# Kernel tuning notes

Hardware: AMD Instinct MI355X
Metric: run time of the kernel (lower is better)

The kernel has to match this reference:

```python
"""Hybrid post-norm (DeepNorm) decoder layer with parallel head groups.

Each layer applies three post-normalised sub-layers to the residual stream x:
  1. hybrid token mixer: one combined input projection D_MODEL -> 3072 columns, split into
     a Conformer convolution group (GLU -> causal depthwise conv width 31 -> LayerNorm -> swish)
     and a RetNet retention group (rotary q/k, multi-scale exponential decay, chunkwise-recurrent
     form, per-head GroupNorm, swish output gate); the two group outputs (512 + 512 channels) are
     concatenated and mapped by one output projection.
  2. cross-attention (4 heads) from every position into 256 memory tokens `mem`.
  3. dense squared-ReLU MLP (hidden 4 * D_MODEL).
  Residual rule for each sub-layer: x <- LayerNorm(alpha * x + f(x)), alpha = (2*DEPTH)^(1/4).
Inputs : x (BATCH, SEQ, D_MODEL), mem (BATCH, 256, D_MODEL), per-layer weights stacked on a
         leading DEPTH axis.
Output : (BATCH, SEQ, D_MODEL).
"""
import jax, jax.numpy as jnp
from jax import lax

D_MODEL = 1024
BATCH = 8
SEQ = 4096
DEPTH = 1

N_MEM = 256
CONV_WIDTH = D_MODEL // 2
CONV_KERNEL = 31
RET_WIDTH = D_MODEL - CONV_WIDTH
RET_HEADS = 4
RET_HEAD_DIM = RET_WIDTH // RET_HEADS
RET_CHUNK = 128
ROPE_BASE = 10000.0
IN_COLS = 2 * CONV_WIDTH + 4 * RET_WIDTH
SPLITS = (CONV_WIDTH, 2 * CONV_WIDTH, 2 * CONV_WIDTH + RET_WIDTH,
          2 * CONV_WIDTH + 2 * RET_WIDTH, 2 * CONV_WIDTH + 3 * RET_WIDTH)
XATTN_HEADS = 4
XATTN_HEAD_DIM = D_MODEL // XATTN_HEADS
D_FF = 4 * D_MODEL
LN_EPS = 1e-5
DN_ALPHA = (2.0 * DEPTH) ** 0.25
DN_BETA = (8.0 * DEPTH) ** -0.25


def layer_norm(x, g, b):
    xf = x.astype(jnp.float32)
    mu = jnp.mean(xf, axis=-1, keepdims=True)
    var = jnp.mean(jnp.square(xf - mu), axis=-1, keepdims=True)
    y = (xf - mu) * lax.rsqrt(var + LN_EPS)
    return (y * g.astype(jnp.float32) + b.astype(jnp.float32)).astype(x.dtype)


def rotary(t, pos):
    half = t.shape[-1] // 2
    inv = ROPE_BASE ** (-jnp.linspace(0.0, 1.0, half, dtype=jnp.float32))
    ang = pos[:, None] * inv[None, :]
    cos = jnp.cos(ang)[None, :, None, :].astype(t.dtype)
    sin = jnp.sin(ang)[None, :, None, :].astype(t.dtype)
    t1, t2 = t[..., :half], t[..., half:]
    return jnp.concatenate([t1 * cos - t2 * sin, t2 * cos + t1 * sin], axis=-1)


def retention_chunkwise(q, k, v):
    B, S, H, d = q.shape
    C = RET_CHUNK
    n_chunks = S // C
    log_g = jnp.log(1.0 - 2.0 ** (-5.0 - jnp.arange(H, dtype=jnp.float32)))
    idx = jnp.arange(C, dtype=jnp.float32)
    rel = idx[:, None] - idx[None, :]
    decay = jnp.where(rel >= 0, jnp.exp(log_g[:, None, None] * jnp.maximum(rel, 0.0)), 0.0)
    q_dec = jnp.exp(log_g[:, None] * (idx + 1.0))
    k_dec = jnp.exp(log_g[:, None] * (C - 1.0 - idx))
    chunk_dec = jnp.exp(log_g * C)

    def to_chunks(t):
        return t.reshape(B, n_chunks, C, H, d).transpose(1, 0, 3, 2, 4)

    def step(state, qkv):
        qc, kc, vc = qkv
        scores = jnp.einsum('bhnd,bhmd->bhnm', qc, kc) * decay[None]
        intra = jnp.einsum('bhnm,bhmd->bhnd', scores, vc)
        cross = jnp.einsum('bhnd,bhde->bhne', qc * q_dec[None, :, :, None], state)
        new_state = state * chunk_dec[None, :, None, None] + jnp.einsum(
            'bhmd,bhme->bhde', kc * k_dec[None, :, :, None], vc)
        return new_state, intra + cross

    state0 = jnp.zeros((B, H, d, d), jnp.float32)
    _, out = lax.scan(step, state0, (to_chunks(q), to_chunks(k), to_chunks(v)))
    return out.transpose(1, 0, 3, 2, 4).reshape(B, S, H, d)


def hybrid_mixer(x, w_in, conv_w, conv_b, conv_ln_g, conv_ln_b, ret_gn_g, ret_gn_b, w_out):
    B, S, _ = x.shape
    h = x @ w_in
    a, b, q, k, v, g = jnp.split(h, SPLITS, axis=-1)
    u = a * jax.nn.sigmoid(b)
    u = lax.conv_general_dilated(
        u, conv_w[:, None, :].astype(u.dtype), window_strides=(1,),
        padding=[(CONV_KERNEL - 1, 0)], dimension_numbers=('NWC', 'WIO', 'NWC'),
        feature_group_count=CONV_WIDTH) + conv_b
    conv_out = jax.nn.silu(layer_norm(u, conv_ln_g, conv_ln_b))
    pos = jnp.arange(S, dtype=jnp.float32)
    q = rotary(q.reshape(B, S, RET_HEADS, RET_HEAD_DIM), pos) * (RET_HEAD_DIM ** -0.5)
    k = rotary(k.reshape(B, S, RET_HEADS, RET_HEAD_DIM), pos)
    v = v.reshape(B, S, RET_HEADS, RET_HEAD_DIM)
    y = retention_chunkwise(q.astype(jnp.float32), k.astype(jnp.float32), v.astype(jnp.float32))
    mu = jnp.mean(y, axis=-1, keepdims=True)
    var = jnp.mean(jnp.square(y - mu), axis=-1, keepdims=True)
    y = ((y - mu) * lax.rsqrt(var + LN_EPS)).reshape(B, S, RET_WIDTH)
    y = y * ret_gn_g.astype(jnp.float32) + ret_gn_b.astype(jnp.float32)
    ret_out = jax.nn.silu(g) * y.astype(x.dtype)
    return jnp.concatenate([conv_out, ret_out], axis=-1) @ w_out


def memory_cross_attention(x, mem, w_xq, w_xk, w_xv, w_xo):
    B, S, D = x.shape
    M = mem.shape[1]
    q = (x @ w_xq).reshape(B, S, XATTN_HEADS, XATTN_HEAD_DIM)
    k = (mem @ w_xk).reshape(B, M, XATTN_HEADS, XATTN_HEAD_DIM)
    v = (mem @ w_xv).reshape(B, M, XATTN_HEADS, XATTN_HEAD_DIM)
    s = jnp.einsum('bshd,bmhd->bhsm', q, k).astype(jnp.float32) * (XATTN_HEAD_DIM ** -0.5)
    p = jax.nn.softmax(s, axis=-1).astype(x.dtype)
    o = jnp.einsum('bhsm,bmhd->bshd', p, v).reshape(B, S, D)
    return o @ w_xo


def squared_relu_mlp(x, w_up, w_down):
    return jnp.square(jax.nn.relu(x @ w_up)) @ w_down


def setup_inputs(seed: int = 0) -> dict:
    key = jax.random.key(seed)
    ks = jax.random.split(key, 22)
    f32 = jnp.float32
    L, D = DEPTH, D_MODEL

    def dense(k, shape, fan_in, scale=1.0):
        return jax.random.normal(k, shape, f32) * (scale * fan_in ** -0.5)

    def gain(k, shape):
        return 1.0 + 0.02 * jax.random.normal(k, shape, f32)

    def bias(k, shape):
        return 0.02 * jax.random.normal(k, shape, f32)

    return {
        'x': jax.random.normal(ks[0], (BATCH, SEQ, D), f32),
        'mem': jax.random.normal(ks[1], (BATCH, N_MEM, D), f32),
        'w_in': dense(ks[2], (L, D, IN_COLS), D),
        'conv_w': dense(ks[3], (L, CONV_KERNEL, CONV_WIDTH), CONV_KERNEL),
        'conv_b': bias(ks[4], (L, CONV_WIDTH)),
        'conv_ln_g': gain(ks[5], (L, CONV_WIDTH)),
        'conv_ln_b': bias(ks[6], (L, CONV_WIDTH)),
        'ret_gn_g': gain(ks[7], (L, RET_WIDTH)),
        'ret_gn_b': bias(ks[8], (L, RET_WIDTH)),
        'w_out': dense(ks[9], (L, D, D), D, DN_BETA),
        'ln1_g': gain(ks[10], (L, D)),
        'ln1_b': bias(ks[11], (L, D)),
        'w_xq': dense(ks[12], (L, D, D), D),
        'w_xk': dense(ks[13], (L, D, D), D),
        'w_xv': dense(ks[14], (L, D, D), D, DN_BETA),
        'w_xo': dense(ks[15], (L, D, D), D, DN_BETA),
        'ln2_g': gain(ks[16], (L, D)),
        'ln2_b': bias(ks[17], (L, D)),
        'w_up': dense(ks[18], (L, D, D_FF), D, DN_BETA),
        'w_down': dense(ks[19], (L, D_FF, D), D_FF, DN_BETA),
        'ln3_g': gain(ks[20], (L, D)),
        'ln3_b': bias(ks[21], (L, D)),
    }


def reference(x, mem, w_in, conv_w, conv_b, conv_ln_g, conv_ln_b, ret_gn_g, ret_gn_b, w_out,
              ln1_g, ln1_b, w_xq, w_xk, w_xv, w_xo, ln2_g, ln2_b, w_up, w_down, ln3_g, ln3_b):
    for l in range(DEPTH):
        mix = hybrid_mixer(x, w_in[l], conv_w[l], conv_b[l], conv_ln_g[l], conv_ln_b[l],
                           ret_gn_g[l], ret_gn_b[l], w_out[l])
        x = layer_norm(DN_ALPHA * x + mix, ln1_g[l], ln1_b[l])
        xa = memory_cross_attention(x, mem, w_xq[l], w_xk[l], w_xv[l], w_xo[l])
        x = layer_norm(DN_ALPHA * x + xa, ln2_g[l], ln2_b[l])
        ff = squared_relu_mlp(x, w_up[l], w_down[l])
        x = layer_norm(DN_ALPHA * x + ff, ln3_g[l], ln3_b[l])
    return x
```

## Files before the change

### kernel.hip

```cpp
#include <hip/hip_runtime.h>
#include <hip/hip_cooperative_groups.h>
#include <cstdio>
#include <cstdint>
namespace cg = cooperative_groups;
namespace pg8 {
#define PG8_LAS __attribute__((address_space(3)))
typedef unsigned short bf16_t;
typedef short bf16x8 __attribute__((ext_vector_type(8)));
typedef float f32x4 __attribute__((ext_vector_type(4)));
typedef unsigned u32x4 __attribute__((ext_vector_type(4)));
constexpr int BM = 256, BK = 64, HALF = 128, HTB = HALF * BK * 2  , STAGE_BYTES = 8 * HTB, NXCD = 8, WGM = 8;

__host__ __device__ __forceinline__ int lds_byte(int r, int c) { const int st = (r >> 4) * 2 + (c >> 5), rr = r & 15, cc = c & 31, ob = rr * 64 + cc * 2; return st * 1024 + (ob ^ (((ob >> 9) & 1) << 5)); }
__host__ __device__ __forceinline__ void stage_rc(int b, int& R, int& C) { const int st = b / 1024, sb = b % 1024, swz = sb ^ (((sb >> 9) & 1) << 5); R = (st >> 1) * 16 + swz / 64; C = (st & 1) * 32 + (swz % 64) / 2; }
__host__ __device__ __forceinline__ int perm32(int rho) { const int n = rho >> 4, i = rho & 15; return 8 * (i >> 2) + 4 * n + (i & 3); }

struct Unit { int pm, pn; };
struct Gemm { const bf16_t* A; const bf16_t* Bt; int M, N, K; };

struct StaticOrder {
    int nM, nN, nwg, G, c;
    __host__ __device__ void init(int M, int N, int G_, int c_) { nM = M / BM; nN = N / BM; nwg = nM * nN; G = G_; c = c_; }
    __host__ __device__ bool next(int i, Unit& u) const {
        const long L = (long)i * G + c; if (L >= nwg) return false;
// ... 37 lines not shown
                for (int bj = 0; bj < 2; ++bj) { f32x4 v0 = acc[ai][bj][m][0] + bv[bj][0], v1 = acc[ai][bj][m][1] + bv[bj][1];
                    if (ACT == 1) { f32x2 a = gelu_pk((f32x2){v0[0], v0[1]}), b = gelu_pk((f32x2){v0[2], v0[3]}), c = gelu_pk((f32x2){v1[0], v1[1]}), d = gelu_pk((f32x2){v1[2], v1[3]});
                        v0 = (f32x4){a.x, a.y, b.x, b.y}; v1 = (f32x4){c.x, c.y, d.x, d.y}; }
                    v0 = v0 * sc; v1 = v1 * sc; u32x4 w; w.x = cvt_pk_bf16(v0[0], v0[1]); w.y = cvt_pk_bf16(v0[2], v0[3]); w.z = cvt_pk_bf16(v1[0], v1[1]); w.w = cvt_pk_bf16(v1[2], v1[3]);
                    *(u32x4*)(rowp + bj * HALF) = w; } }
    }
};
template <int ACT  > struct EpiStoreBf16 {
    static constexpr bool PERM = true, AFTER_DRAIN = false;
    bf16_t* O; int ldc;
    __device__ __forceinline__ void operator()(const f32x4 (&acc)[2][2][4][2], const Unit& u, int wr, int wc, int fr, int fq) const {
        const int row0 = u.pm * BM + wr * 64 + fr; const int col0 = u.pn * BM + wc * 32 + 8 * fq;
#pragma unroll
        for (int ai = 0; ai < 2; ++ai)
#pragma unroll
            for (int m = 0; m < 4; ++m) { bf16_t* rowp = O + (size_t)(row0 + ai * HALF + m * 16) * ldc + col0;
#pragma unroll
                for (int bj = 0; bj < 2; ++bj) { f32x4 v0 = acc[ai][bj][m][0], v1 = acc[ai][bj][m][1];
                    if (ACT == 1) {
#pragma unroll
                        for (int e = 0; e < 4; ++e) { const float a = fmaxf(v0[e], 0.f), b = fmaxf(v1[e], 0.f); v0[e] = a * a; v1[e] = b * b; } }
                    u32x4 w; w.x = cvt_pk_bf16(v0[0], v0[1]); w.y = cvt_pk_bf16(v0[2], v0[3]); w.z = cvt_pk_bf16(v1[0], v1[1]); w.w = cvt_pk_bf16(v1[2], v1[3]);
                    *(u32x4*)(rowp + bj * HALF) = w; } }
    }
};
struct EpiResF32 {
    static constexpr bool PERM = false, AFTER_DRAIN = false;
    const float* base; float* out; int ldc; float alpha;
    __device__ __forceinline__ void operator()(const f32x4 (&acc)[2][2][4][2], const Unit& u, int wr, int wc, int fr, int fq) const {
        const int col0 = u.pn * BM + wc * 32 + 4 * fq;
#pragma unroll
        for (int ai = 0; ai < 2; ++ai)
#pragma unroll
            for (int m = 0; m < 4; ++m) { const size_t off = (size_t)(u.pm * BM + ai * HALF + wr * 64 + m * 16 + fr) * ldc + col0;
#pragma unroll
                for (int bj = 0; bj < 2; ++bj)
#pragma unroll
                    for (int n = 0; n < 2; ++n) { const f32x4 bs = *(const f32x4*)(base + off + bj * HALF + n * 16); const f32x4 o = bs * alpha + acc[ai][bj][m][n];
                        *(f32x4*)(out + off + bj * HALF + n * 16) = o; } }
    }
};
template <class Epi, class Sched, bool ALIGN_EPI = false, bool SP2 = false>
__device__ __forceinline__ void gemm_phase(PG8_LAS unsigned char* lds, const Gemm g, const Sched& S, const Epi& E) {
    const int tid = threadIdx.x, wid = __builtin_amdgcn_readfirstlane(tid >> 6), lane = tid & 63, wr = wid >> 2, wc = wid & 3, fr = lane & 15, fq = lane >> 4;
    const int K = g.K, nt = K / BK;
    unsigned voffA[2], voffB[2];
// ... 110 lines not shown
#undef PG8_BAR
#undef PG8_SCHED
}
}

constexpr int NB = 8, SEQ = 4096, DM = 1024, T = NB * SEQ, NMEM = 256, MEMT = NB * NMEM;
constexpr int CW = 512, CKW = 31, RH = 4, RD = 128, RC = 128, NCH = SEQ / RC, INC = 3072;
constexpr int COL_A = 0, COL_B = 512, COL_Q = 1024, COL_K = 1536, COL_V = 2048, COL_G = 2560;
constexpr int XH = 4, XD = 256, FF = 4096;
constexpr float LN_EPS = 1e-5f;
constexpr float DN_ALPHA = 1.189207115002721f;
constexpr int NPHASE = 14;

constexpr size_t MiB = 1u << 20;
constexpr size_t WS_ROPE = 2 * MiB;
constexpr size_t WS_WIN = 8 * MiB, WS_WOUT = 14 * MiB, WS_WXQ = 16 * MiB, WS_WXK = 18 * MiB, WS_WXV = 20 * MiB, WS_WXO = 22 * MiB, WS_WUP = 24 * MiB, WS_WDN = 32 * MiB;
constexpr size_t WS_MEMB = 40 * MiB, WS_KM = 44 * MiB, WS_VT = 48 * MiB;
constexpr size_t WS_XB = 64 * MiB;
constexpr size_t WS_CAT = 128 * MiB;
constexpr size_t WS_H = 192 * MiB;
constexpr size_t WS_KV = 384 * MiB;
constexpr size_t WS_SBF = 448 * MiB;
constexpr size_t WS_HID = 192 * MiB;
constexpr size_t WS_END = 480 * MiB;

constexpr int LDS_BYTES = 147456;
constexpr int NWAVES = 8;

#define GAS __attribute__((address_space(1)))
#define LAS __attribute__((address_space(3)))
typedef unsigned short bf16;
typedef unsigned v4u __attribute__((ext_vector_type(4)));
typedef unsigned v2u __attribute__((ext_vector_type(2)));
typedef float f32x4 __attribute__((ext_vector_type(4)));
typedef short bf16x8 __attribute__((ext_vector_type(8)));
typedef short s16x4 __attribute__((ext_vector_type(4)));
#define LDS_WAIT() asm volatile("s_waitcnt lgkmcnt(0)" ::: "memory")

__device__ __forceinline__ unsigned f2bf(float f) { unsigned u = __builtin_bit_cast(unsigned, f); return (u + 0x7fffu + ((u >> 16) & 1u)) >> 16; }
__device__ __forceinline__ unsigned pk2(float lo, float hi) { return f2bf(lo) | (f2bf(hi) << 16); }
__device__ __forceinline__ float bflo(unsigned w) { return __builtin_bit_cast(float, w << 16); }
__device__ __forceinline__ float bfhi(unsigned w) { return __builtin_bit_cast(float, w & 0xffff0000u); }
__device__ __forceinline__ float bf1(bf16 b) { return __builtin_bit_cast(float, (unsigned)b << 16); }
__device__ __forceinline__ float wave_sum(float v) {
#pragma unroll
    for (int o = 1; o < 64; o <<= 1) v += __shfl_xor(v, o);
    return v;
}
__device__ __forceinline__ float sigmoidf_(float v) { return 1.0f / (1.0f + __expf(-v)); }

static __device__ const float ROPE_INV[64] = {
1.000000000e+00f, 8.639884591e-01f, 7.464760542e-01f, 6.449466348e-01f, 5.572264791e-01f, 4.814372361e-01f, 4.159561992e-01f, 3.593813479e-01f, 3.105013072e-01f, 2.682695389e-01f, 2.317818105e-01f, 2.002568096e-01f, 1.730195731e-01f, 1.494868994e-01f, 1.291549653e-01f, 1.115883961e-01f, 9.641107172e-02f, 8.329805732e-02f, 7.196855545e-02f, 6.218000501e-02f, 5.372280627e-02f, 4.641588405e-02f, 4.010278732e-02f, 3.464834765e-02f, 2.993577160e-02f, 2.586415969e-02f, 2.234633639e-02f, 1.930697635e-02f, 1.668100432e-02f, 1.441219542e-02f, 1.245197095e-02f, 1.075835899e-02f, 9.295094758e-03f, 8.030855097e-03f, 6.938565988e-03f, 5.994841456e-03f, 5.179473665e-03f, 4.475004971e-03f, 3.866352839e-03f, 3.340484342e-03f, 2.886140021e-03f, 2.493591513e-03f, 2.154434333e-03f, 1.861406374e-03f, 1.608233550e-03f, 1.389495214e-03f, 1.200507861e-03f, 1.037224894e-03f, 8.961503627e-04f, 7.742635789e-04f, 6.689548027e-04f, 5.779691855e-04f, 4.993587499e-04f, 4.314401885e-04f, 3.727593576e-04f, 3.220597864e-04f, 2.782559022e-04f, 2.404099068e-04f, 2.077113895e-04f, 1.794602285e-04f, 1.550515735e-04f, 1.339627779e-04f, 1.157422885e-04f, 9.999999747e-05f };

struct Args {
    const float* in[22]; float* out; unsigned char* ws; int ph_lo, ph_hi;
};

__device__ __forceinline__ void p0_transpose_item(const float* W, int K, int N, bf16* WT, LAS float* scr, int item, int lane) {
    const int nblk = N / 32, kb = item / nblk, nb = item % nblk, k0 = 64 * kb, n0 = 32 * nb;
#pragma unroll 8
    for (int i = 0; i < 32; ++i) { const int kk = 2 * i + (lane >> 5); scr[kk * 33 + (lane & 31)] = W[(size_t)(k0 + kk) * N + n0 + (lane & 31)]; }
    LDS_WAIT(); asm volatile("" ::: "memory");
    const int c = lane & 7;
#pragma unroll
    for (int j = 0; j < 4; ++j) { const int n = (lane >> 3) + 8 * j; const LAS float* s = scr + (8 * c) * 33 + n;
        v4u o; o.x = pk2(s[0 * 33], s[1 * 33]); o.y = pk2(s[2 * 33], s[3 * 33]); o.z = pk2(s[4 * 33], s[5 * 33]); o.w = pk2(s[6 * 33], s[7 * 33]);
        *(v4u*)(WT + (size_t)(n0 + n) * K + k0 + 8 * c) = o; }
    LDS_WAIT(); asm volatile("" ::: "memory");
}
__device__ __forceinline__ void cvt_rows(const float* src, bf16* dst, int n8, int gt, int NT) {
    for (int i = gt; i < n8; i += NT) {
        const f32x4 a = *(const f32x4*)(src + (size_t)i * 8), b = *(const f32x4*)(src + (size_t)i * 8 + 4);
        v4u o; o.x = pk2(a.x, a.y); o.y = pk2(a.z, a.w); o.z = pk2(b.x, b.y); o.w = pk2(b.z, b.w);
        *(v4u*)(dst + (size_t)i * 8) = o; }
}
__device__ __forceinline__ void p0_prologue(const Args& A, LAS unsigned char* lds, int vcu, int G, int tid, int wave, int lane) {
    unsigned char* ws = A.ws;
    LAS float* scr = (LAS float*)(lds + wave * 16384);
    const int gw = vcu * NWAVES + wave, NGW = G * NWAVES;
    constexpr int I_IN = 16 * 96, I_SQ = 16 * 32, I_UP = 16 * 128, I_DN = 64 * 32;
    constexpr int NITEMS = I_IN + 5 * I_SQ + I_UP + I_DN;
    for (int it = gw; it < NITEMS; it += NGW) {
        int r = it;
        if (r < I_IN) { p0_transpose_item(A.in[2], 1024, 3072, (bf16*)(ws + WS_WIN), scr, r, lane); continue; } r -= I_IN;
        if (r < I_SQ) { p0_transpose_item(A.in[9], 1024, 1024, (bf16*)(ws + WS_WOUT), scr, r, lane); continue; } r -= I_SQ;
        if (r < I_SQ) { p0_transpose_item(A.in[12], 1024, 1024, (bf16*)(ws + WS_WXQ), scr, r, lane); continue; } r -= I_SQ;
        if (r < I_SQ) { p0_transpose_item(A.in[13], 1024, 1024, (bf16*)(ws + WS_WXK), scr, r, lane); continue; } r -= I_SQ;
        if (r < I_SQ) { p0_transpose_item(A.in[14], 1024, 1024, (bf16*)(ws + WS_WXV), scr, r, lane); continue; } r -= I_SQ;
        if (r < I_SQ) { p0_transpose_item(A.in[15], 1024, 1024, (bf16*)(ws + WS_WXO), scr, r, lane); continue; } r -= I_SQ;
        if (r < I_UP) { p0_transpose_item(A.in[18], 1024, 4096, (bf16*)(ws + WS_WUP), scr, r, lane); continue; } r -= I_UP;
        p0_transpose_item(A.in[19], 4096, 1024, (bf16*)(ws + WS_WDN), scr, r, lane);
    }
    const int gt = vcu * 512 + tid, NT = G * 512;
    cvt_rows(A.in[0], (bf16*)(ws + WS_XB), T * DM / 8, gt, NT);
    cvt_rows(A.in[1], (bf16*)(ws + WS_MEMB), MEMT * DM / 8, gt, NT);
    float* cosT = (float*)(ws + WS_ROPE); float* sinT = cosT + SEQ * 64;
    for (int i = gt; i < SEQ * 64; i += NT) {
        const int pos = i >> 6, j = i & 63;
        const float ang = (float)pos * ROPE_INV[j];
        const double a = (double)ang; const double kq = rint(a * 0.63661977236758134308);
        const double r = a - kq * 1.57079632679489661923; const double r2 = r * r;
        double s = -2.5052108385441718775e-08; s = s * r2 + 2.7557319223985890653e-06; s = s * r2 - 1.9841269841269841270e-04; s = s * r2 + 8.3333333333333333333e-03; s = s * r2 - 1.6666666666666666667e-01; s = s * r2 * r + r;
        double c = 2.0876756987868098979e-09; c = c * r2 - 2.7557319223985890653e-07; c = c * r2 + 2.4801587301587301587e-05; c = c * r2 - 1.3888888888888888889e-03; c = c * r2 + 4.1666666666666666667e-02; c = c * r2 - 0.5; c = c * r2 + 1.0;
        const int q = ((int)kq) & 3;
        const double sv = (q == 0) ? s : (q == 1) ? c : (q == 2) ? -s : -c;
        const double cv = (q == 0) ? c : (q == 1) ? -s : (q == 2) ? -c : s;
        cosT[i] = (float)cv; sinT[i] = (float)sv;
// ... 3 lines not shown
__device__ __forceinline__ void ln_phase(float* io, const float* g, const float* b, bf16* ob, int vcu, int G, int wave, int lane) {
    const int gw = vcu * NWAVES + wave, NGW = G * NWAVES;
    f32x4 gv[4], bv[4];
#pragma unroll
    for (int j = 0; j < 4; ++j) { gv[j] = *(const f32x4*)(g + 4 * (lane + 64 * j)); bv[j] = *(const f32x4*)(b + 4 * (lane + 64 * j)); }
    for (int m = gw; m < T; m += NGW) {
        f32x4* xr = (f32x4*)(io + (size_t)m * DM) + lane;
        f32x4 v[4]; float s = 0.f;
#pragma unroll
        for (int j = 0; j < 4; ++j) { v[j] = xr[64 * j]; s += (v[j].x + v[j].y) + (v[j].z + v[j].w); }
        const float mean = wave_sum(s) * (1.f / DM); float s2 = 0.f;
#pragma unroll
        for (int j = 0; j < 4; ++j) { v[j] = v[j] - mean; s2 += (v[j].x * v[j].x + v[j].y * v[j].y) + (v[j].z * v[j].z + v[j].w * v[j].w); }
        const float rstd = 1.f / sqrtf(wave_sum(s2) * (1.f / DM) + LN_EPS);
#pragma unroll
        for (int j = 0; j < 4; ++j) { v[j] = v[j] * rstd * gv[j] + bv[j]; xr[64 * j] = v[j]; }
        if (ob) { unsigned long long* o8 = (unsigned long long*)(ob + (size_t)m * DM) + lane;
#pragma unroll
            for (int j = 0; j < 4; ++j) o8[64 * j] = (unsigned long long)pk2(v[j].x, v[j].y) | ((unsigned long long)pk2(v[j].z, v[j].w) << 32); }
    }
}

__device__ __forceinline__ void conv_phase(const Args& A, LAS unsigned char* lds, int vcu, int G, int tid, int wave, int lane) {
    const bf16* h = (const bf16*)(A.ws + WS_H); bf16* cat = (bf16*)(A.ws + WS_CAT);
    const float* conv_w = A.in[3]; const int c = tid;
    float w[CKW];
#pragma unroll
    for (int j = 0; j < CKW; ++j) w[j] = conv_w[j * CW + c];
    const float bias = A.in[4][c];
    LAS float* ybuf = (LAS float*)lds;
    f32x4 g0 = *(const f32x4*)(A.in[5] + 8 * lane), g1 = *(const f32x4*)(A.in[5] + 8 * lane + 4);
    f32x4 b0 = *(const f32x4*)(A.in[6] + 8 * lane), b1 = *(const f32x4*)(A.in[6] + 8 * lane + 4);
    for (int unit = vcu; unit < NB * (SEQ / 32); unit += G) {
        const int b = unit / (SEQ / 32), t0 = (unit % (SEQ / 32)) * 32;
        float u[62];
        const bf16* hp = h + ((long)b * SEQ + t0 - 30) * (long)INC + c;
#pragma unroll
        for (int i = 0; i < 62; ++i) {
            if (t0 - 30 + i >= 0) { const float a = bf1(hp[(long)i * INC + COL_A]), bb = bf1(hp[(long)i * INC + COL_B]); u[i] = a * sigmoidf_(bb); }
            else u[i] = 0.f;
        }
#pragma unroll
        for (int tt = 0; tt < 32; ++tt) { float y = bias;
#pragma unroll
            for (int j = 0; j < CKW; ++j) y += w[j] * u[tt + j];
            ybuf[tt * CW + c] = y; }
        __syncthreads();
#pragma unroll
        for (int k = 0; k < 4; ++k) { const int tt = 4 * wave + k;
            const LAS f32x4* yr = (const LAS f32x4*)(ybuf + tt * CW) + 2 * lane;
            f32x4 v0 = yr[0], v1 = yr[1];
            const float mean = wave_sum((v0.x + v0.y) + (v0.z + v0.w) + (v1.x + v1.y) + (v1.z + v1.w)) * (1.f / CW);
            v0 = v0 - mean; v1 = v1 - mean;
            const float var = wave_sum((v0.x * v0.x + v0.y * v0.y) + (v0.z * v0.z + v0.w * v0.w) + (v1.x * v1.x + v1.y * v1.y) + (v1.z * v1.z + v1.w * v1.w)) * (1.f / CW);
            const float rstd = 1.f / sqrtf(var + LN_EPS);
            v0 = v0 * rstd * g0 + b0; v1 = v1 * rstd * g1 + b1;
#pragma unroll
            for (int e = 0; e < 4; ++e) { v0[e] = v0[e] * sigmoidf_(v0[e]); v1[e] = v1[e] * sigmoidf_(v1[e]); }
            v4u o; o.x = pk2(v0.x, v0.y); o.y = pk2(v0.z, v0.w); o.z = pk2(v1.x, v1.y); o.w = pk2(v1.z, v1.w);
            *(v4u*)(cat + ((size_t)b * SEQ + t0 + tt) * DM + 8 * lane) = o; }
        __syncthreads();
    }
}

constexpr int RP = 136;
template <bool TRANSPOSED, bool KDEC>
__device__ __forceinline__ void stage_rot(const bf16* h, size_t row0, int col0, int pos0, const float* cosT, const float* sinT, float sc, float lg2, LAS bf16* dst, int tid) {
#pragma unroll
    for (int k = 0; k < 2; ++k) {
        const int item = tid + 512 * k; const int m = item & 127, i = item >> 7;
        const bf16* hp = h + (row0 + m) * INC + col0 + 8 * i;
        const v4u k1 = *(const v4u*)hp, k2 = *(const v4u*)(hp + 64);
        const float* cp = cosT + (size_t)(pos0 + m) * 64 + 8 * i; const float* sp = sinT + (size_t)(pos0 + m) * 64 + 8 * i;
        const f32x4 c0 = *(const f32x4*)cp, c1 = *(const f32x4*)(cp + 4), s0 = *(const f32x4*)sp, s1 = *(const f32x4*)(sp + 4);
        float a[8], bq[8], cs[8], sn[8];
        a[0] = bflo(k1.x); a[1] = bfhi(k1.x); a[2] = bflo(k1.y); a[3] = bfhi(k1.y); a[4] = bflo(k1.z); a[5] = bfhi(k1.z); a[6] = bflo(k1.w); a[7] = bfhi(k1.w);
        bq[0] = bflo(k2.x); bq[1] = bfhi(k2.x); bq[2] = bflo(k2.y); bq[3] = bfhi(k2.y); bq[4] = bflo(k2.z); bq[5] = bfhi(k2.z); bq[6] = bflo(k2.w); bq[7] = bfhi(k2.w);
        cs[0] = c0.x; cs[1] = c0.y; cs[2] = c0.z; cs[3] = c0.w; cs[4] = c1.x; cs[5] = c1.y; cs[6] = c1.z; cs[7] = c1.w;
        sn[0] = s0.x; sn[1] = s0.y; sn[2] = s0.z; sn[3] = s0.w; sn[4] = s1.x; sn[5] = s1.y; sn[6] = s1.z; sn[7] = s1.w;
        float scl = sc; if (KDEC) scl *= exp2f(lg2 * (float)(127 - m));
        float o1[8], o2[8];
#pragma unroll
        for (int j = 0; j < 8; ++j) { o1[j] = (a[j] * cs[j] - bq[j] * sn[j]) * scl; o2[j] = (bq[j] * cs[j] + a[j] * sn[j]) * scl; }
        if (TRANSPOSED) {
#pragma unroll
// ... 116 lines not shown
        for (int et = 0; et < 8; ++et) { yi[et] = yi[et] + yc[et] * qdec; s1 += (yi[et].x + yi[et].y) + (yi[et].z + yi[et].w); }
        s1 += __shfl_xor(s1, 16); s1 += __shfl_xor(s1, 32);
        const float mean = s1 * (1.f / RD); float s2 = 0.f;
#pragma unroll
        for (int et = 0; et < 8; ++et) { yi[et] = yi[et] - mean; s2 += (yi[et].x * yi[et].x + yi[et].y * yi[et].y) + (yi[et].z * yi[et].z + yi[et].w * yi[et].w); }
        s2 += __shfl_xor(s2, 16); s2 += __shfl_xor(s2, 32);
        const float rstd = 1.f / sqrtf(s2 * (1.f / RD) + LN_EPS);
        const size_t row = row0 + n;
#pragma unroll
        for (int et = 0; et < 8; ++et) { const int e = 16 * et + 4 * fq;
            const f32x4 gg = *(const f32x4*)(gng + hd * RD + e), gb = *(const f32x4*)(gnb + hd * RD + e);
            const v2u gw = *(const v2u*)(h + row * INC + COL_G + hd * RD + e);
            const float g0 = bflo(gw.x), g1 = bfhi(gw.x), g2 = bflo(gw.y), g3 = bfhi(gw.y);
            f32x4 o = yi[et] * rstd * gg + gb;
            o.x *= g0 * sigmoidf_(g0); o.y *= g1 * sigmoidf_(g1); o.z *= g2 * sigmoidf_(g2); o.w *= g3 * sigmoidf_(g3);
            v2u w; w.x = pk2(o.x, o.y); w.y = pk2(o.z, o.w);
            *(v2u*)(cat + row * DM + CW + hd * RD + e) = w; }
        __syncthreads();
    }
}

constexpr int XP = 264;
__device__ __forceinline__ void xattn_phase(const Args& A, LAS unsigned char* lds, int vcu, int G, int tid, int wave, int lane) {
    bf16* QO = (bf16*)(A.ws + WS_CAT); const bf16* KM = (const bf16*)(A.ws + WS_KM); const bf16* VTm = (const bf16*)(A.ws + WS_VT);
    LAS bf16* L = (LAS bf16*)lds;
    const int fr = lane & 15, fq = lane >> 4;
    constexpr float SC = 0.0625f * 1.4426950408889634f;
    for (int unit = vcu; unit < NB * XH * (SEQ / 128); unit += G) {
        const int qb = unit % (SEQ / 128), hd = (unit / (SEQ / 128)) % XH, b = unit / ((SEQ / 128) * XH);
#pragma unroll
        for (int k = 0; k < 16; ++k) { const int item = tid + 512 * k; const int m = item >> 5, i = item & 31;
            *(LAS v4u*)(L + m * XP + 8 * i) = *(const v4u*)(KM + ((size_t)b * NMEM + m) * DM + hd * XD + 8 * i); }
        const size_t row = (size_t)b * SEQ + qb * 128 + 16 * wave + fr;
        bf16x8 qf[8];
#pragma unroll
        for (int kd = 0; kd < 8; ++kd) qf[kd] = *(const bf16x8*)(QO + row * DM + hd * XD + 8 * fq + 32 * kd);
        __syncthreads();
        f32x4 s[16];
#pragma unroll
        for (int mt = 0; mt < 16; ++mt) { s[mt] = (f32x4){0.f, 0.f, 0.f, 0.f};
#pragma unroll
            for (int kd = 0; kd < 8; ++kd) { const bf16x8 kf = *(const LAS bf16x8*)(L + (16 * mt + fr) * XP + 8 * fq + 32 * kd);
                s[mt] = __builtin_amdgcn_mfma_f32_16x16x32_bf16(kf, qf[kd], s[mt], 0, 0, 0); } }
        float mx = -3.0e38f;
#pragma unroll
        for (int mt = 0; mt < 16; ++mt) mx = fmaxf(mx, fmaxf(fmaxf(s[mt].x, s[mt].y), fmaxf(s[mt].z, s[mt].w)));
        mx = fmaxf(mx, __shfl_xor(mx, 16)); mx = fmaxf(mx, __shfl_xor(mx, 32));
// ... 3 lines not shown
#pragma unroll
            for (int r = 0; r < 4; ++r) p[r] = exp2f((s[mt][r] - mx) * SC);
            sum += (p.x + p.y) + (p.z + p.w); pk[mt].x = pk2(p.x, p.y); pk[mt].y = pk2(p.z, p.w); }
        sum += __shfl_xor(sum, 16); sum += __shfl_xor(sum, 32);
        const float inv = 1.0f / sum;
        __syncthreads();
#pragma unroll
        for (int k = 0; k < 16; ++k) { const int item = tid + 512 * k; const int d = item >> 5, i = item & 31;
            *(LAS v4u*)(L + d * XP + 8 * i) = *(const v4u*)(VTm + ((size_t)hd * XD + d) * MEMT + b * NMEM + 8 * i); }
        __syncthreads();
        f32x4 o[16];
#pragma unroll
        for (int dt = 0; dt < 16; ++dt) o[dt] = (f32x4){0.f, 0.f, 0.f, 0.f};
#pragma unroll
        for (int kt = 0; kt < 8; ++kt) {
            const bf16x8 pf = __builtin_bit_cast(bf16x8, (v4u){pk[2 * kt].x, pk[2 * kt].y, pk[2 * kt + 1].x, pk[2 * kt + 1].y});
#pragma unroll
            for (int dt = 0; dt < 16; ++dt) { const LAS bf16* vp = L + (16 * dt + fr) * XP + 32 * kt + 4 * fq;
                const v2u v0 = *(const LAS v2u*)vp, v1 = *(const LAS v2u*)(vp + 16);
                const bf16x8 vf = __builtin_bit_cast(bf16x8, (v4u){v0.x, v0.y, v1.x, v1.y});
                o[dt] = __builtin_amdgcn_mfma_f32_16x16x32_bf16(vf, pf, o[dt], 0, 0, 0); } }
#pragma unroll
        for (int dt = 0; dt < 16; ++dt) { const f32x4 v = o[dt] * inv; v2u w; w.x = pk2(v.x, v.y); w.y = pk2(v.z, v.w);
            *(v2u*)(QO + row * DM + hd * XD + 16 * dt + 4 * fq) = w; }
        __syncthreads();
    }
}

#define XB_TMO      128
#define XB_XCNT(j)  (256  + 64 * (j))
#define XB_XSUB(j)  (1280 + 64 * (j))
#define XB_XGEN(j)  (2304 + 64 * (j))
#define XB_TOP      3328
#define XB_TOPGEN   3392
#define XCD_BAR_WORDS 3456
#define XB_SPIN_CAP (1u << 18)

__device__ __forceinline__ unsigned xb_ld(unsigned* p)              { return __hip_atomic_load(p, __ATOMIC_RELAXED, __HIP_MEMORY_SCOPE_AGENT); }
__device__ __forceinline__ unsigned xb_add(unsigned* p, unsigned v) { return __hip_atomic_fetch_add(p, v, __ATOMIC_RELAXED, __HIP_MEMORY_SCOPE_AGENT); }
__device__ __forceinline__ unsigned xb_xcc_id() { return (unsigned)__builtin_amdgcn_s_getreg((3 << 11) | 20) & 0xFu; }
#define XB_SPIN(cond, bar) do { unsigned _sp = 0; while (cond) { __builtin_amdgcn_s_sleep(1); \
    if ((++_sp & 255u) == 0u) { if (xb_ld(&(bar)[XB_TMO])) break; if (_sp > XB_SPIN_CAP) { atomicAdd(&(bar)[XB_TMO], 1u); break; } } } } while (0)

struct XcdBarrier {
    unsigned* bar; unsigned x;
    volatile LAS unsigned* st;
};
// ... 39 lines not shown
            asm volatile("s_waitcnt vmcnt(0)" ::: "memory");
        } else {
            XB_SPIN(xb_ld(&bar[XB_XGEN(b.x)]) == gen, bar);
            __builtin_amdgcn_fence(__ATOMIC_ACQUIRE, "agent");
            asm volatile("s_waitcnt vmcnt(0)" ::: "memory");
        }
    }
    __syncthreads();
}

__global__ void __launch_bounds__(NWAVES * 64, 2) fwd_megakernel(Args args) {
    extern __shared__ __attribute__((aligned(16))) unsigned char lds_raw[];
    LAS unsigned char* lds = (LAS unsigned char*)lds_raw;
    const int tid = threadIdx.x, lane = tid & 63, wave = __builtin_amdgcn_readfirstlane(tid >> 6);
    const int G = gridDim.x; const int bx = blockIdx.x; const int vcu = (G % 8 == 0) ? (bx % 8) * (G / 8) + bx / 8 : bx;
    unsigned char* ws = args.ws;
    const int lo = args.ph_lo, hi = args.ph_hi;
    cg::grid_group grid = cg::this_grid();
    if (lo > 1000) grid.sync();
    volatile LAS unsigned* xst = (volatile LAS unsigned*)(lds + LDS_BYTES - 64);
    if (tid < 2) xst[tid] = 0u;
    __syncthreads();
    const XcdBarrier xbar = xcd_barrier_post((unsigned*)ws, xst);
#define IN(k) (lo <= (k) && (k) < hi)
#define SEAM(k) do { if (IN(k) && IN((k) + 1)) xcd_barrier(xbar); } while (0)
    bf16* XB = (bf16*)(ws + WS_XB); bf16* CAT = (bf16*)(ws + WS_CAT); bf16* H = (bf16*)(ws + WS_H); bf16* HID = (bf16*)(ws + WS_HID);

    if (IN(0)) { p0_prologue(args, lds, vcu, G, tid, wave, lane); __syncthreads(); }
    SEAM(0);
    if (IN(1)) {
        { pg8::Gemm g{(const bf16*)(ws + WS_MEMB), (const bf16*)(ws + WS_WXK), MEMT, DM, DM}; pg8::StaticOrder S; S.init(MEMT, DM, G, bx);
          pg8::EpiStoreBf16<0> E{(bf16*)(ws + WS_KM), DM};
          pg8::gemm_phase<pg8::EpiStoreBf16<0>, pg8::StaticOrder, true, true>(lds, g, S, E); }
        { pg8::Gemm g{(const bf16*)(ws + WS_WXV), (const bf16*)(ws + WS_MEMB), DM, MEMT, DM}; pg8::StaticOrder S; S.init(DM, MEMT, G, (bx + G - 32) % G);
          pg8::EpiStoreBf16<0> E{(bf16*)(ws + WS_VT), MEMT};
          pg8::gemm_phase<pg8::EpiStoreBf16<0>, pg8::StaticOrder, true, true>(lds, g, S, E); }
        { pg8::Gemm g{XB, (const bf16*)(ws + WS_WIN), T, INC, DM}; pg8::StaticOrder S; S.init(T, INC, G, bx);
          pg8::EpiStoreBf16<0> E{H, INC};
          pg8::gemm_phase<pg8::EpiStoreBf16<0>, pg8::StaticOrder, true, true>(lds, g, S, E); }
    }
    SEAM(1);
    if (IN(2)) { conv_phase(args, lds, vcu, G, tid, wave, lane); ret_kv_phase(args, lds, vcu, G, tid, wave, lane); }
    SEAM(2);
    if (IN(3)) ret_scan_phase(args, vcu, G, tid);
    SEAM(3);
    if (IN(4)) ret_out_phase(args, lds, vcu, G, tid, wave, lane);
    SEAM(4);
    if (IN(5)) {
        pg8::Gemm g{CAT, (const bf16*)(ws + WS_WOUT), T, DM, DM}; pg8::StaticOrder S; S.init(T, DM, G, bx);
        pg8::EpiResF32 E{args.in[0], args.out, DM, DN_ALPHA};
        pg8::gemm_phase<pg8::EpiResF32, pg8::StaticOrder, true, true>(lds, g, S, E);
    }
    SEAM(5);
    if (IN(6)) ln_phase(args.out, args.in[10], args.in[11], XB, vcu, G, wave, lane);
    SEAM(6);
    if (IN(7)) {
        pg8::Gemm g{XB, (const bf16*)(ws + WS_WXQ), T, DM, DM}; pg8::StaticOrder S; S.init(T, DM, G, bx);
        pg8::EpiStoreBf16<0> E{CAT, DM};
        pg8::gemm_phase<pg8::EpiStoreBf16<0>, pg8::StaticOrder, true, true>(lds, g, S, E);
    }
    SEAM(7);
    if (IN(8)) xattn_phase(args, lds, vcu, G, tid, wave, lane);
    SEAM(8);
    if (IN(9)) {
        pg8::Gemm g{CAT, (const bf16*)(ws + WS_WXO), T, DM, DM}; pg8::StaticOrder S; S.init(T, DM, G, bx);
        pg8::EpiResF32 E{args.out, args.out, DM, DN_ALPHA};
        pg8::gemm_phase<pg8::EpiResF32, pg8::StaticOrder, true, true>(lds, g, S, E);
    }
    SEAM(9);
    if (IN(10)) ln_phase(args.out, args.in[16], args.in[17], XB, vcu, G, wave, lane);
    SEAM(10);
    if (IN(11)) {
        pg8::Gemm g{XB, (const bf16*)(ws + WS_WUP), T, FF, DM}; pg8::StaticOrder S; S.init(T, FF, G, bx);
        pg8::EpiStoreBf16<1> E{HID, FF};
        pg8::gemm_phase<pg8::EpiStoreBf16<1>, pg8::StaticOrder, true, true>(lds, g, S, E);
    }
    SEAM(11);
    if (IN(12)) {
        pg8::Gemm g{HID, (const bf16*)(ws + WS_WDN), T, DM, FF}; pg8::StaticOrder S; S.init(T, DM, G, bx);
        pg8::EpiResF32 E{args.out, args.out, DM, DN_ALPHA};
        pg8::gemm_phase<pg8::EpiResF32, pg8::StaticOrder, true, true>(lds, g, S, E);
    }
    SEAM(12);
    if (IN(13)) ln_phase(args.out, args.in[20], args.in[21], nullptr, vcu, G, wave, lane);
#undef IN
#undef SEAM
}

#ifndef MK_MULTI
#define MK_MULTI 0
#endif
extern "C" void kernel_launch(void* const* d_in, const int* in_sizes, int n_in, void* d_out, int out_size, void* d_ws, size_t ws_size, hipStream_t stream) {
    static int grid = 0;
    if (grid == 0) {
        if (n_in != 22 || out_size != T * DM || ws_size < WS_END) { fprintf(stderr, "kernel_launch: unexpected problem (n_in %d, out %d, ws %zu)\n", n_in, out_size, ws_size); grid = -1; return; }
        int dev = 0, cus = 0, per_cu = 0;
        if (hipGetDevice(&dev) != hipSuccess || hipDeviceGetAttribute(&cus, hipDeviceAttributeMultiprocessorCount, dev) != hipSuccess) { grid = -1; return; }
        if (hipFuncSetAttribute((const void*)fwd_megakernel, hipFuncAttributeMaxDynamicSharedMemorySize, LDS_BYTES) != hipSuccess) { fprintf(stderr, "kernel_launch: hipFuncSetAttribute failed\n"); grid = -1; return; }
        if (hipOccupancyMaxActiveBlocksPerMultiprocessor(&per_cu, (const void*)fwd_megakernel, NWAVES * 64, LDS_BYTES) != hipSuccess || per_cu < 1) { fprintf(stderr, "kernel_launch: occupancy query gave %d\n", per_cu); (void)hipGetLastError(); per_cu = 1; }
        grid = cus * (per_cu > 1 ? 1 : per_cu);
    }
    if (grid < 0) return;
    if (hipMemsetAsync(d_ws, 0, 16384, stream) != hipSuccess) { fprintf(stderr, "kernel_launch: memset failed\n"); return; }
    Args a{};
    for (int i = 0; i < 22; ++i) a.in[i] = (const float*)d_in[i];
    a.out = (float*)d_out; a.ws = (unsigned char*)d_ws;
#if MK_MULTI
// ... 14 lines not shown
```

Before: 1.660 ms.

## Fuse GLU into input-projection GEMM epilogue and prefetch conv inputs via LDS

Permutes the transposed w_in columns so each 256-wide output tile of the input-projection GEMM holds matching GLU value and gate halves. The epilogue then applies the sigmoid gate and writes a compact 512-channel buffer, instead of storing both halves to the 3072-wide H buffer for the conv phase to re-read and gate. The conv phase now loads this compact buffer with vectorised, register-prefetched loads staged through LDS, and the cross-attention output goes to XB so the output projection reads from there. Default-disabled probe macros are also added to repeat individual phases for timing. The cost is an extra 32 MiB workspace region and added complexity in the weight-permutation index mapping.

```diff
diff --git a/kernel.hip b/kernel.hip
--- a/kernel.hip
+++ b/kernel.hip
@@ -83,6 +83,34 @@
                         for (int e = 0; e < 4; ++e) { const float a = fmaxf(v0[e], 0.f), b = fmaxf(v1[e], 0.f); v0[e] = a * a; v1[e] = b * b; } }
                     u32x4 w; w.x = cvt_pk_bf16(v0[0], v0[1]); w.y = cvt_pk_bf16(v0[2], v0[3]); w.z = cvt_pk_bf16(v1[0], v1[1]); w.w = cvt_pk_bf16(v1[2], v1[3]);
                     *(u32x4*)(rowp + bj * HALF) = w; } }
+    }
+};
+struct EpiG1 {
+    static constexpr bool PERM = true, AFTER_DRAIN = false;
+    bf16_t* H; bf16_t* U;
+    __device__ __forceinline__ void operator()(const f32x4 (&acc)[2][2][4][2], const Unit& u, int wr, int wc, int fr, int fq) const {
+        const int row0 = u.pm * BM + wr * 64 + fr;
+        if (u.pn < 4) {
+            const int colu = u.pn * 128 + wc * 32 + 8 * fq;
+#pragma unroll
+            for (int ai = 0; ai < 2; ++ai)
+#pragma unroll
+                for (int m = 0; m < 4; ++m) { f32x4 v0 = acc[ai][0][m][0], v1 = acc[ai][0][m][1]; const f32x4 g0 = acc[ai][1][m][0], g1 = acc[ai][1][m][1];
+#pragma unroll
+                    for (int e = 0; e < 4; ++e) { v0[e] *= __builtin_amdgcn_rcpf(1.0f + __expf(-g0[e])); v1[e] *= __builtin_amdgcn_rcpf(1.0f + __expf(-g1[e])); }
+                    u32x4 w; w.x = cvt_pk_bf16(v0[0], v0[1]); w.y = cvt_pk_bf16(v0[2], v0[3]); w.z = cvt_pk_bf16(v1[0], v1[1]); w.w = cvt_pk_bf16(v1[2], v1[3]);
+                    *(u32x4*)(U + (size_t)(row0 + ai * HALF + m * 16) * 512 + colu) = w; }
+        } else {
+            const int col0 = u.pn * BM + wc * 32 + 8 * fq;
+#pragma unroll
+            for (int ai = 0; ai < 2; ++ai)
+#pragma unroll
+                for (int m = 0; m < 4; ++m) { bf16_t* rowp = H + (size_t)(row0 + ai * HALF + m * 16) * 3072 + col0;
+#pragma unroll
+                    for (int bj = 0; bj < 2; ++bj) { const f32x4 v0 = acc[ai][bj][m][0], v1 = acc[ai][bj][m][1];
+                        u32x4 w; w.x = cvt_pk_bf16(v0[0], v0[1]); w.y = cvt_pk_bf16(v0[2], v0[3]); w.z = cvt_pk_bf16(v1[0], v1[1]); w.w = cvt_pk_bf16(v1[2], v1[3]);
+                        *(u32x4*)(rowp + bj * HALF) = w; } }
+        }
     }
 };
 struct EpiResF32 {
@@ -239,7 +267,8 @@
 constexpr size_t WS_KV = 384 * MiB;
 constexpr size_t WS_SBF = 448 * MiB;
 constexpr size_t WS_HID = 192 * MiB;
-constexpr size_t WS_END = 480 * MiB;
+constexpr size_t WS_U = 480 * MiB;
+constexpr size_t WS_END = 512 * MiB;
 
 constexpr int LDS_BYTES = 147456;
 constexpr int NWAVES = 8;
@@ -273,8 +302,10 @@
     const float* in[22]; float* out; unsigned char* ws; int ph_lo, ph_hi;
 };
 
+template <bool GLU = false>
 __device__ __forceinline__ void p0_transpose_item(const float* W, int K, int N, bf16* WT, LAS float* scr, int item, int lane) {
     const int nblk = N / 32, kb = item / nblk, nb = item % nblk, k0 = 64 * kb, n0 = 32 * nb;
+    const int r0 = !GLU ? n0 : (n0 < 512) ? (n0 >> 7) * 256 + (n0 & 127) : (n0 < 1024) ? ((n0 - 512) >> 7) * 256 + 128 + (n0 & 127) : n0;
 #pragma unroll 8
     for (int i = 0; i < 32; ++i) { const int kk = 2 * i + (lane >> 5); scr[kk * 33 + (lane & 31)] = W[(size_t)(k0 + kk) * N + n0 + (lane & 31)]; }
     LDS_WAIT(); asm volatile("" ::: "memory");
@@ -282,7 +313,7 @@
 #pragma unroll
     for (int j = 0; j < 4; ++j) { const int n = (lane >> 3) + 8 * j; const LAS float* s = scr + (8 * c) * 33 + n;
         v4u o; o.x = pk2(s[0 * 33], s[1 * 33]); o.y = pk2(s[2 * 33], s[3 * 33]); o.z = pk2(s[4 * 33], s[5 * 33]); o.w = pk2(s[6 * 33], s[7 * 33]);
-        *(v4u*)(WT + (size_t)(n0 + n) * K + k0 + 8 * c) = o; }
+        *(v4u*)(WT + (size_t)(r0 + n) * K + k0 + 8 * c) = o; }
     LDS_WAIT(); asm volatile("" ::: "memory");
 }
 __device__ __forceinline__ void cvt_rows(const float* src, bf16* dst, int n8, int gt, int NT) {
@@ -299,7 +330,7 @@
     constexpr int NITEMS = I_IN + 5 * I_SQ + I_UP + I_DN;
     for (int it = gw; it < NITEMS; it += NGW) {
         int r = it;
-        if (r < I_IN) { p0_transpose_item(A.in[2], 1024, 3072, (bf16*)(ws + WS_WIN), scr, r, lane); continue; } r -= I_IN;
+        if (r < I_IN) { p0_transpose_item<true>(A.in[2], 1024, 3072, (bf16*)(ws + WS_WIN), scr, r, lane); continue; } r -= I_IN;
         if (r < I_SQ) { p0_transpose_item(A.in[9], 1024, 1024, (bf16*)(ws + WS_WOUT), scr, r, lane); continue; } r -= I_SQ;
         if (r < I_SQ) { p0_transpose_item(A.in[12], 1024, 1024, (bf16*)(ws + WS_WXQ), scr, r, lane); continue; } r -= I_SQ;
         if (r < I_SQ) { p0_transpose_item(A.in[13], 1024, 1024, (bf16*)(ws + WS_WXK), scr, r, lane); continue; } r -= I_SQ;
@@ -349,24 +380,32 @@
 }
 
 __device__ __forceinline__ void conv_phase(const Args& A, LAS unsigned char* lds, int vcu, int G, int tid, int wave, int lane) {
-    const bf16* h = (const bf16*)(A.ws + WS_H); bf16* cat = (bf16*)(A.ws + WS_CAT);
+    const bf16* U = (const bf16*)(A.ws + WS_U); bf16* cat = (bf16*)(A.ws + WS_CAT);
     const float* conv_w = A.in[3]; const int c = tid;
     float w[CKW];
 #pragma unroll
     for (int j = 0; j < CKW; ++j) w[j] = conv_w[j * CW + c];
     const float bias = A.in[4][c];
-    LAS float* ybuf = (LAS float*)lds;
-    f32x4 g0 = *(const f32x4*)(A.in[5] + 8 * lane), g1 = *(const f32x4*)(A.in[5] + 8 * lane + 4);
-    f32x4 b0 = *(const f32x4*)(A.in[6] + 8 * lane), b1 = *(const f32x4*)(A.in[6] + 8 * lane + 4);
-    for (int unit = vcu; unit < NB * (SEQ / 32); unit += G) {
+    LAS bf16* ubuf = (LAS bf16*)lds;
+    LAS float* ybuf = (LAS float*)(lds + 63488);
+    const f32x4 g0 = *(const f32x4*)(A.in[5] + 8 * lane), g1 = *(const f32x4*)(A.in[5] + 8 * lane + 4);
+    const f32x4 b0 = *(const f32x4*)(A.in[6] + 8 * lane), b1 = *(const f32x4*)(A.in[6] + 8 * lane + 4);
+    constexpr int NU = NB * (SEQ / 32);
+    v4u pre[8];
+#define CONV_PREFETCH(unit_) do { const int b_ = (unit_) / (SEQ / 32), t0_ = ((unit_) % (SEQ / 32)) * 32; \
+        _Pragma("unroll") for (int k = 0; k < 8; ++k) { const int p = tid + 512 * k; const int row = p >> 6, ch = p & 63; const int t = t0_ - 30 + row; \
+            if (p < 62 * 64 && t >= 0) pre[k] = *(const v4u*)(U + ((size_t)b_ * SEQ + t) * CW + 8 * ch); else pre[k] = (v4u){0u, 0u, 0u, 0u}; } } while (0)
+    int unit = vcu;
+    if (unit < NU) CONV_PREFETCH(unit);
+    for (; unit < NU; unit += G) {
         const int b = unit / (SEQ / 32), t0 = (unit % (SEQ / 32)) * 32;
+#pragma unroll
+        for (int k = 0; k < 8; ++k) { const int p = tid + 512 * k; if (p < 62 * 64) *(LAS v4u*)(ubuf + 8 * p) = pre[k]; }
+        __syncthreads();
         float u[62];
-        const bf16* hp = h + ((long)b * SEQ + t0 - 30) * (long)INC + c;
-#pragma unroll
-        for (int i = 0; i < 62; ++i) {
-            if (t0 - 30 + i >= 0) { const float a = bf1(hp[(long)i * INC + COL_A]), bb = bf1(hp[(long)i * INC + COL_B]); u[i] = a * sigmoidf_(bb); }
-            else u[i] = 0.f;
-        }
+#pragma unroll
+        for (int i = 0; i < 62; ++i) u[i] = bf1(ubuf[i * CW + c]);
+        if (unit + G < NU) CONV_PREFETCH(unit + G);
 #pragma unroll
         for (int tt = 0; tt < 32; ++tt) { float y = bias;
 #pragma unroll
@@ -386,8 +425,9 @@
             for (int e = 0; e < 4; ++e) { v0[e] = v0[e] * sigmoidf_(v0[e]); v1[e] = v1[e] * sigmoidf_(v1[e]); }
             v4u o; o.x = pk2(v0.x, v0.y); o.y = pk2(v0.z, v0.w); o.z = pk2(v1.x, v1.y); o.w = pk2(v1.z, v1.w);
             *(v4u*)(cat + ((size_t)b * SEQ + t0 + tt) * DM + 8 * lane) = o; }
-        __syncthreads();
-    }
+    }
+#undef CONV_PREFETCH
+    __syncthreads();
 }
 
 constexpr int RP = 136;
@@ -550,7 +590,7 @@
 
 constexpr int XP = 264;
 __device__ __forceinline__ void xattn_phase(const Args& A, LAS unsigned char* lds, int vcu, int G, int tid, int wave, int lane) {
-    bf16* QO = (bf16*)(A.ws + WS_CAT); const bf16* KM = (const bf16*)(A.ws + WS_KM); const bf16* VTm = (const bf16*)(A.ws + WS_VT);
+    const bf16* QO = (const bf16*)(A.ws + WS_CAT); bf16* OB = (bf16*)(A.ws + WS_XB); const bf16* KM = (const bf16*)(A.ws + WS_KM); const bf16* VTm = (const bf16*)(A.ws + WS_VT);
     LAS bf16* L = (LAS bf16*)lds;
     const int fr = lane & 15, fq = lane >> 4;
     constexpr float SC = 0.0625f * 1.4426950408889634f;
@@ -600,7 +640,7 @@
                 o[dt] = __builtin_amdgcn_mfma_f32_16x16x32_bf16(vf, pf, o[dt], 0, 0, 0); } }
 #pragma unroll
         for (int dt = 0; dt < 16; ++dt) { const f32x4 v = o[dt] * inv; v2u w; w.x = pk2(v.x, v.y); w.y = pk2(v.z, v.w);
-            *(v2u*)(QO + row * DM + hd * XD + 16 * dt + 4 * fq) = w; }
+            *(v2u*)(OB + row * DM + hd * XD + 16 * dt + 4 * fq) = w; }
         __syncthreads();
     }
 }
@@ -686,11 +726,18 @@
     if (tid < 2) xst[tid] = 0u;
     __syncthreads();
     const XcdBarrier xbar = xcd_barrier_post((unsigned*)ws, xst);
+#ifndef PROBE_K
+#define PROBE_K -1
+#endif
+#ifndef PROBE_NBAR
+#define PROBE_NBAR 0
+#endif
+#define REPS(k) (((k) == PROBE_K) ? 2 : 1)
 #define IN(k) (lo <= (k) && (k) < hi)
 #define SEAM(k) do { if (IN(k) && IN((k) + 1)) xcd_barrier(xbar); } while (0)
     bf16* XB = (bf16*)(ws + WS_XB); bf16* CAT = (bf16*)(ws + WS_CAT); bf16* H = (bf16*)(ws + WS_H); bf16* HID = (bf16*)(ws + WS_HID);
 
-    if (IN(0)) { p0_prologue(args, lds, vcu, G, tid, wave, lane); __syncthreads(); }
+    if (IN(0)) { p0_prologue(args, lds, vcu, G, tid, wave, lane); __syncthreads(); if (PROBE_K == 0) { xcd_barrier(xbar); p0_prologue(args, lds, vcu, G, tid, wave, lane); __syncthreads(); } }
     SEAM(0);
     if (IN(1)) {
         { pg8::Gemm g{(const bf16*)(ws + WS_MEMB), (const bf16*)(ws + WS_WXK), MEMT, DM, DM}; pg8::StaticOrder S; S.init(MEMT, DM, G, bx);
@@ -700,8 +747,13 @@
           pg8::EpiStoreBf16<0> E{(bf16*)(ws + WS_VT), MEMT};
           pg8::gemm_phase<pg8::EpiStoreBf16<0>, pg8::StaticOrder, true, true>(lds, g, S, E); }
         { pg8::Gemm g{XB, (const bf16*)(ws + WS_WIN), T, INC, DM}; pg8::StaticOrder S; S.init(T, INC, G, bx);
-          pg8::EpiStoreBf16<0> E{H, INC};
-          pg8::gemm_phase<pg8::EpiStoreBf16<0>, pg8::StaticOrder, true, true>(lds, g, S, E); }
+          pg8::EpiG1 E{H, (bf16*)(ws + WS_U)};
+          pg8::gemm_phase<pg8::EpiG1, pg8::StaticOrder, true, true>(lds, g, S, E); }
+        if (PROBE_K == 1) { xcd_barrier(xbar);
+        { pg8::Gemm g{XB, (const bf16*)(ws + WS_WIN), T, INC, DM}; pg8::StaticOrder S; S.init(T, INC, G, bx);
+          pg8::EpiG1 E{H, (bf16*)(ws + WS_U)};
+          pg8::gemm_phase<pg8::EpiG1, pg8::StaticOrder, true, true>(lds, g, S, E); }
+        }
     }
     SEAM(1);
     if (IN(2)) { conv_phase(args, lds, vcu, G, tid, wave, lane); ret_kv_phase(args, lds, vcu, G, tid, wave, lane); }
@@ -709,11 +761,21 @@
     if (IN(3)) ret_scan_phase(args, vcu, G, tid);
     SEAM(3);
     if (IN(4)) ret_out_phase(args, lds, vcu, G, tid, wave, lane);
+    if (PROBE_K == 2) { xcd_barrier(xbar); conv_phase(args, lds, vcu, G, tid, wave, lane); ret_kv_phase(args, lds, vcu, G, tid, wave, lane); xcd_barrier(xbar); ret_scan_phase(args, vcu, G, tid); xcd_barrier(xbar); ret_out_phase(args, lds, vcu, G, tid, wave, lane); }
+    if (PROBE_K == 20) { xcd_barrier(xbar); conv_phase(args, lds, vcu, G, tid, wave, lane); }
+    if (PROBE_K == 21) { xcd_barrier(xbar); ret_kv_phase(args, lds, vcu, G, tid, wave, lane); }
+    if (PROBE_K == 22) { xcd_barrier(xbar); ret_scan_phase(args, vcu, G, tid); }
+    if (PROBE_K == 23) { xcd_barrier(xbar); ret_out_phase(args, lds, vcu, G, tid, wave, lane); }
     SEAM(4);
     if (IN(5)) {
         pg8::Gemm g{CAT, (const bf16*)(ws + WS_WOUT), T, DM, DM}; pg8::StaticOrder S; S.init(T, DM, G, bx);
         pg8::EpiResF32 E{args.in[0], args.out, DM, DN_ALPHA};
         pg8::gemm_phase<pg8::EpiResF32, pg8::StaticOrder, true, true>(lds, g, S, E);
+        if (PROBE_K == 5) { xcd_barrier(xbar);
+        pg8::Gemm g{CAT, (const bf16*)(ws + WS_WOUT), T, DM, DM}; pg8::StaticOrder S; S.init(T, DM, G, bx);
+        pg8::EpiResF32 E{args.in[0], args.out, DM, DN_ALPHA};
+        pg8::gemm_phase<pg8::EpiResF32, pg8::StaticOrder, true, true>(lds, g, S, E);
+        }
     }
     SEAM(5);
     if (IN(6)) ln_phase(args.out, args.in[10], args.in[11], XB, vcu, G, wave, lane);
@@ -722,12 +784,17 @@
         pg8::Gemm g{XB, (const bf16*)(ws + WS_WXQ), T, DM, DM}; pg8::StaticOrder S; S.init(T, DM, G, bx);
         pg8::EpiStoreBf16<0> E{CAT, DM};
         pg8::gemm_phase<pg8::EpiStoreBf16<0>, pg8::StaticOrder, true, true>(lds, g, S, E);
+        if (PROBE_K == 7) { xcd_barrier(xbar);
+        pg8::Gemm g{XB, (const bf16*)(ws + WS_WXQ), T, DM, DM}; pg8::StaticOrder S; S.init(T, DM, G, bx);
+        pg8::EpiStoreBf16<0> E{CAT, DM};
+        pg8::gemm_phase<pg8::EpiStoreBf16<0>, pg8::StaticOrder, true, true>(lds, g, S, E);
+        }
     }
     SEAM(7);
-    if (IN(8)) xattn_phase(args, lds, vcu, G, tid, wave, lane);
+    if (IN(8)) { xattn_phase(args, lds, vcu, G, tid, wave, lane); if (PROBE_K == 8) { xcd_barrier(xbar); xattn_phase(args, lds, vcu, G, tid, wave, lane); } }
     SEAM(8);
     if (IN(9)) {
-        pg8::Gemm g{CAT, (const bf16*)(ws + WS_WXO), T, DM, DM}; pg8::StaticOrder S; S.init(T, DM, G, bx);
+        pg8::Gemm g{XB, (const bf16*)(ws + WS_WXO), T, DM, DM}; pg8::StaticOrder S; S.init(T, DM, G, bx);
         pg8::EpiResF32 E{args.out, args.out, DM, DN_ALPHA};
         pg8::gemm_phase<pg8::EpiResF32, pg8::StaticOrder, true, true>(lds, g, S, E);
     }
@@ -738,6 +805,11 @@
         pg8::Gemm g{XB, (const bf16*)(ws + WS_WUP), T, FF, DM}; pg8::StaticOrder S; S.init(T, FF, G, bx);
         pg8::EpiStoreBf16<1> E{HID, FF};
         pg8::gemm_phase<pg8::EpiStoreBf16<1>, pg8::StaticOrder, true, true>(lds, g, S, E);
+        if (PROBE_K == 11) { xcd_barrier(xbar);
+        pg8::Gemm g{XB, (const bf16*)(ws + WS_WUP), T, FF, DM}; pg8::StaticOrder S; S.init(T, FF, G, bx);
+        pg8::EpiStoreBf16<1> E{HID, FF};
+        pg8::gemm_phase<pg8::EpiStoreBf16<1>, pg8::StaticOrder, true, true>(lds, g, S, E);
+        }
     }
     SEAM(11);
     if (IN(12)) {
@@ -747,6 +819,7 @@
     }
     SEAM(12);
     if (IN(13)) ln_phase(args.out, args.in[20], args.in[21], nullptr, vcu, G, wave, lane);
+    for (int i_ = 0; i_ < PROBE_NBAR; ++i_) xcd_barrier(xbar);
 #undef IN
 #undef SEAM
 }
```

Result: faster. 1.565 ms (-5.7%).
